# Performance work log

Measured on AMD Instinct MI355X. Metric: run time of the kernel, lower is better.

Reference implementation:

```python
import math
import jax
import jax.numpy as jnp
from jax import lax
import numpy as np


D_MODEL = 1024
BATCH = 2
SEQ = 16384
DEPTH = 2
DEC_BATCH = 16
DEC_SEQ = 2048

PLE_DIM = 256
D_FF = 2816
ROPE_THETA = 10000.0
NORM_EPS = 1e-6
Q_BLOCK = 128
N_BRANCH = 4
BRANCH_WIDTH = 256
NEG_BIG = -1e30

MLA_HEADS = 4
MLA_Q_RANK = 256
MLA_KV_RANK = 128
MLA_NOPE = 64
MLA_ROPE = 32
MLA_V = 64

DIFF_HEADS = 4
DIFF_HD = 32
DIFF_VD = 2 * DIFF_HD
DIFF_QK = 2 * DIFF_HEADS * DIFF_HD
DIFF_V_COLS = DIFF_HEADS * DIFF_VD

DN_HEADS = 4
DN_DK = 64
DN_DV = 64
DN_CONV = 5
DN_CHUNK = 64
DN_QKV = DN_HEADS * (2 * DN_DK + DN_DV)

DIL_GROUPS = ((128, 1), (512, 4), (2048, 16))
DIL_HEADS = 4
DIL_HD = 64
DIL_COLS = len(DIL_GROUPS) * DIL_HEADS * DIL_HD

IN_SIZES = (MLA_Q_RANK, MLA_KV_RANK, MLA_ROPE,
            DIFF_QK, DIFF_QK, DIFF_V_COLS,
            DN_QKV, DN_HEADS, DN_HEADS, DN_HEADS, DN_HEADS, DN_HEADS * DN_DV,
            DIL_COLS, DIL_COLS, DIL_COLS)
IN_COLS = sum(IN_SIZES)


def rmsnorm(x, g):
    xf = x.astype(jnp.float32)
    y = xf * lax.rsqrt(jnp.mean(xf * xf, axis=-1, keepdims=True) + NORM_EPS)
    return (y * g.astype(jnp.float32)).astype(x.dtype)


def l2norm(x):
    return x * lax.rsqrt(jnp.sum(x * x, axis=-1, keepdims=True) + NORM_EPS)


def swiglu(x, w1, w3, w2):
    return (jax.nn.silu(x @ w1) * (x @ w3)) @ w2


def rope(x):
    S, d = x.shape[1], x.shape[-1]
    inv = ROPE_THETA ** (-jnp.arange(0, d, 2, dtype=jnp.float32) / d)
    ang = jnp.arange(S, dtype=jnp.float32)[:, None] * inv[None, :]
    cos = jnp.cos(ang)[None, :, None, :]
    sin = jnp.sin(ang)[None, :, None, :]
    xf = x.astype(jnp.float32)
    x1, x2 = xf[..., : d // 2], xf[..., d // 2:]
    return jnp.concatenate([x1 * cos - x2 * sin, x2 * cos + x1 * sin], axis=-1).astype(x.dtype)


def split_cols(t, sizes):
    offs = np.cumsum(sizes)[:-1].tolist()
    return jnp.split(t, offs, axis=-1)


def softmax_attention(q, k, v, scale):
    B, S, H, dk = q.shape
    nb = S // Q_BLOCK
    qb = jnp.moveaxis(q.reshape(B, nb, Q_BLOCK, H, dk), 1, 0)

    def block(qi):
        s = jnp.einsum('bqhd,bkhd->bhqk', qi, k, preferred_element_type=jnp.float32) * scale
        p = jax.nn.softmax(s, axis=-1).astype(v.dtype)
        return jnp.einsum('bhqk,bkhe->bqhe', p, v)

    o = lax.map(block, qb)
    return jnp.moveaxis(o, 0, 1).reshape(B, S, H, v.shape[-1])


def mla_mixer(c_q, c_kv, k_r, q_norm, kv_norm, w_uq, w_ukv):
    B, S, _ = c_q.shape
    q = (rmsnorm(c_q, q_norm) @ w_uq).reshape(B, S, MLA_HEADS, MLA_NOPE + MLA_ROPE)
    q = jnp.concatenate([q[..., :MLA_NOPE], rope(q[..., MLA_NOPE:])], axis=-1)
    kv = (rmsnorm(c_kv, kv_norm) @ w_ukv).reshape(B, S, MLA_HEADS, MLA_NOPE + MLA_V)
    k_nope, v = kv[..., :MLA_NOPE], kv[..., MLA_NOPE:]
    k_rope = rope(k_r[:, :, None, :])
    k = jnp.concatenate([k_nope, jnp.broadcast_to(k_rope, (B, S, MLA_HEADS, MLA_ROPE))], axis=-1)
    o = softmax_attention(q, k, v, (MLA_NOPE + MLA_ROPE) ** -0.5)
    return o.reshape(B, S, MLA_HEADS * MLA_V)


def diff_mixer(q, k, v, lam, subln, lambda_init):
    B, S, _ = q.shape
    H, d = DIFF_HEADS, DIFF_HD
    q = rope(q.reshape(B, S, 2 * H, d)).reshape(B, S, H, 2, d)
    k = rope(k.reshape(B, S, 2 * H, d)).reshape(B, S, H, 2, d)
    v = v.reshape(B, S, H, DIFF_VD)
    lf = lam.astype(jnp.float32)
    lambda_full = jnp.exp(jnp.sum(lf[0] * lf[1])) - jnp.exp(jnp.sum(lf[2] * lf[3])) + lambda_init
    nb = S // Q_BLOCK
    qb = jnp.moveaxis(q.reshape(B, nb, Q_BLOCK, H, 2, d), 1, 0)

    def block(qi):
        s = jnp.einsum('bqhmd,bkhmd->bhmqk', qi, k, preferred_element_type=jnp.float32) * d ** -0.5
        p = jax.nn.softmax(s, axis=-1)
        a = (p[:, :, 0] - lambda_full * p[:, :, 1]).astype(v.dtype)
        return jnp.einsum('bhqk,bkhe->bqhe', a, v)

    o = jnp.moveaxis(lax.map(block, qb), 0, 1).reshape(B, S, H, DIFF_VD)
    o = rmsnorm(o, subln) * (1.0 - lambda_init)
    return o.reshape(B, S, H * DIFF_VD)


def short_conv(x, w):
    K, C = w.shape
    pad = (K - 1) // 2
    return lax.conv_general_dilated(x, w[:, None, :].astype(x.dtype), window_strides=(1,),
                                    padding=[(pad, pad)], dimension_numbers=('NWC', 'WIO', 'NWC'),
                                    feature_group_count=C)


def gated_delta_chunked(q, k, v, beta, g):
    B, S, H, dk = q.shape
    dv = v.shape[-1]
    C = DN_CHUNK
    N = S // C

    def chunks(t):
        return jnp.swapaxes(t.reshape((B, N, C) + t.shape[2:]), 2, 3)

    qc, kc, vc, bc = chunks(q), chunks(k), chunks(v), chunks(beta)
    gc = jnp.cumsum(chunks(g), axis=-1)
    idx = jnp.arange(C)
    incl = idx[:, None] >= idx[None, :]
    strict = idx[:, None] > idx[None, :]
    decay = jnp.exp(jnp.where(incl, gc[..., :, None] - gc[..., None, :], -jnp.inf))
    kb = kc * bc[..., None]
    a_mat = jnp.where(strict, jnp.einsum('bnhid,bnhjd->bnhij', kb, kc) * decay, 0.0)
    t_mat = a_mat + jnp.eye(C, dtype=a_mat.dtype)
    rhs = jnp.concatenate([vc * bc[..., None], kb * jnp.exp(gc)[..., None]], axis=-1)
    sol = lax.linalg.triangular_solve(t_mat, rhs, left_side=True, lower=True, unit_diagonal=True)
    u, w = sol[..., :dv], sol[..., dv:]
    intra = jnp.einsum('bnhid,bnhjd->bnhij', qc, kc) * decay
    q_dec = qc * jnp.exp(gc)[..., None]
    k_dec = kc * jnp.exp(gc[..., -1:] - gc)[..., None]
    g_last = jnp.exp(gc[..., -1])

    def step(state, xs):
        u_i, w_i, q_i, k_i, a_i, gl = xs
        v_new = u_i - jnp.einsum('bhcd,bhde->bhce', w_i, state)
        o_i = jnp.einsum('bhcd,bhde->bhce', q_i, state) + jnp.einsum('bhij,bhje->bhie', a_i, v_new)
        state = state * gl[..., None, None] + jnp.einsum('bhcd,bhce->bhde', k_i, v_new)
        return state, o_i

    xs = tuple(jnp.moveaxis(t, 1, 0) for t in (u, w, q_dec, k_dec, intra, g_last))
    state0 = jnp.zeros((B, H, dk, dv), jnp.float32)
    _, o = lax.scan(step, state0, xs)
    return jnp.transpose(o, (1, 0, 3, 2, 4)).reshape(B, S, H, dv)


def deltanet_mixer(qkv, a_f, b_f, a_b, b_b, z, conv_w, a_log, dt_bias, out_norm):
    B, S, _ = qkv.shape
    H = DN_HEADS
    act = jax.nn.silu(short_conv(qkv, conv_w))
    q, k, v = jnp.split(act, [H * DN_DK, 2 * H * DN_DK], axis=-1)
    q = l2norm(q.reshape(B, S, H, DN_DK).astype(jnp.float32)) * DN_DK ** -0.5
    k = l2norm(k.reshape(B, S, H, DN_DK).astype(jnp.float32))
    v = v.reshape(B, S, H, DN_DV).astype(jnp.float32)
    al = a_log.astype(jnp.float32)
    dtb = dt_bias.astype(jnp.float32)
    beta_f = jax.nn.sigmoid(b_f.astype(jnp.float32))
    g_f = -jnp.exp(al[0]) * jax.nn.softplus(a_f.astype(jnp.float32) + dtb[0])
    beta_b = jax.nn.sigmoid(b_b.astype(jnp.float32))
    g_b = -jnp.exp(al[1]) * jax.nn.softplus(a_b.astype(jnp.float32) + dtb[1])
    flip = lambda t: jnp.flip(t, axis=1)
    o_f = gated_delta_chunked(q, k, v, beta_f, g_f)
    o_b = flip(gated_delta_chunked(flip(q), flip(k), flip(v), flip(beta_b), flip(g_b)))
    o = rmsnorm(o_f + o_b, out_norm) * jax.nn.silu(z.reshape(B, S, H, DN_DV).astype(jnp.float32))
    return o.reshape(B, S, H * DN_DV).astype(qkv.dtype)


def dilated_window_attention(q, k, v, dilation, radius):
    B, S, H, d = q.shape
    L = S // dilation
    blk = radius
    nb = -(-L // blk)
    Lp = nb * blk
    Bp = B * dilation

    def by_residue(t):
        return jnp.transpose(t.reshape(B, L, dilation, H, d), (0, 2, 1, 3, 4)).reshape(Bp, L, H, d)

    qr = jnp.pad(by_residue(q), ((0, 0), (0, Lp - L), (0, 0), (0, 0))).reshape(Bp, nb, blk, H, d)

    def windows(t):
        tb = jnp.pad(by_residue(t), ((0, 0), (blk, Lp - L + blk), (0, 0), (0, 0))).reshape(Bp, nb + 2, blk, H, d)
        return jnp.concatenate([tb[:, :-2], tb[:, 1:-1], tb[:, 2:]], axis=2)

    kw, vw = windows(k), windows(v)
    s = jnp.einsum('bnqhd,bnkhd->bnhqk', qr, kw, preferred_element_type=jnp.float32) * d ** -0.5
    bi = jnp.arange(nb)[:, None, None] * blk
    t_idx = bi + jnp.arange(blk)[None, :, None]
    u_idx = bi - blk + jnp.arange(3 * blk)[None, None, :]
    valid = (jnp.abs(u_idx - t_idx) <= radius) & (u_idx >= 0) & (u_idx < L)
    s = jnp.where(valid[None, :, None], s, NEG_BIG)
    m = jnp.max(s, axis=-1, keepdims=True)
    e = jnp.exp(s - m)
    den = jnp.sum(e, axis=-1, keepdims=True)
    o = jnp.einsum('bnhqk,bnkhd->bnqhd', (e / den).astype(vw.dtype), vw)
    lse = (m + jnp.log(den))[..., 0]
    o = o.reshape(Bp, Lp, H, d)[:, :L]
    o = jnp.transpose(o.reshape(B, dilation, L, H, d), (0, 2, 1, 3, 4)).reshape(B, S, H, d)
    lse = jnp.transpose(lse, (0, 1, 3, 2)).reshape(Bp, Lp, H)[:, :L]
    lse = jnp.transpose(lse.reshape(B, dilation, L, H), (0, 2, 1, 3)).reshape(B, S, H)
    return o, lse


def dilated_mixer(q, k, v):
    B, S, _ = q.shape
    G = len(DIL_GROUPS)
    q = rope(q.reshape(B, S, G * DIL_HEADS, DIL_HD)).reshape(B, S, G, DIL_HEADS, DIL_HD)
    k = rope(k.reshape(B, S, G * DIL_HEADS, DIL_HD)).reshape(B, S, G, DIL_HEADS, DIL_HD)
    v = v.reshape(B, S, G, DIL_HEADS, DIL_HD)
    outs, lses = [], []
    for gi, (window, dilation) in enumerate(DIL_GROUPS):
        o_g, lse_g = dilated_window_attention(q[:, :, gi], k[:, :, gi], v[:, :, gi], dilation,
                                              window // (2 * dilation))
        outs.append(o_g.astype(jnp.float32))
        lses.append(lse_g)
    alpha = jax.nn.softmax(jnp.stack(lses, axis=0), axis=0)
    o = jnp.sum(alpha[..., None] * jnp.stack(outs, axis=0), axis=0)
    return o.reshape(B, S, DIL_HEADS * DIL_HD).astype(q.dtype)


def encoder_layer(x, p_l, w, li):
    x = x + 0.5 * swiglu(rmsnorm(x, w['norm_ff1']), w['ff1_w1'], w['ff1_w3'], w['ff1_w2'])
    h = rmsnorm(x, w['norm_mix'])
    (cq, ckv, kr, bq, bk, bv, cqkv, caf, cbf, cab, cbb, cz, dq, dk, dv) = split_cols(h @ w['w_in'], IN_SIZES)
# ... rest of the reference not shown
```

## Files before the change

### kernel.hip

```cpp
#include <hip/hip_runtime.h>
#include <hip/hip_cooperative_groups.h>
#include <stdint.h>
#include <stdio.h>
namespace cg = cooperative_groups;

typedef unsigned short bf16_t;
using bf16x8 = __attribute__((ext_vector_type(8))) short;
using bf16x4 = __attribute__((ext_vector_type(4))) short;
using f32x16 = __attribute__((ext_vector_type(16))) float;
using f32x4 = __attribute__((ext_vector_type(4))) float;
using u32x4 = __attribute__((ext_vector_type(4))) unsigned;
using u32x2 = __attribute__((ext_vector_type(2))) unsigned;

#define DI __device__ __forceinline__
#define MFMA32(a, b, c) __builtin_amdgcn_mfma_f32_32x32x16_bf16((a), (b), (c), 0, 0, 0)
#define MFMA16(a, b, c) __builtin_amdgcn_mfma_f32_16x16x32_bf16((a), (b), (c), 0, 0, 0)

constexpr int TG = 32768;
constexpr int NPR = 4608;
constexpr float EPS = 1e-6f;
constexpr float LOG2E = 1.4426950408889634f;
constexpr float DEFER_THR = 8.f;
constexpr int C_CQ = 0, C_CKV = 256, C_BQ = 384, C_BK = 640, C_BV = 896, C_DNQKV = 1152, C_Z = 1920,
              C_DQ = 2176, C_DK = 2944, C_DV = 3712;
constexpr size_t MiB = 1048576;
constexpr size_t OFF_WB = 0, OFF_TAB = 57 * MiB, OFF_CNT = 63 * MiB, OFF_N = 64 * MiB, OFF_PR = 128 * MiB,
                 OFF_Q = 416 * MiB, OFF_K = 440 * MiB, OFF_V = 464 * MiB, OFF_AB = 480 * MiB, OFF_OD = 482 * MiB,
                 OFF_LSE = 530 * MiB, OFF_OF = 532 * MiB, OFF_OB = 548 * MiB, WS_NEED = 564 * MiB;
constexpr size_t W_FF1_1 = 0, W_FF1_3 = 2883584, W_FF1_2 = 5767168, W_IN = 8650752, W_UQ = 13369344,
                 W_UKV = 13467648, W_G = 13533184, W_B = 17727488, W_O = 18776064, W_FF2_1 = 19824640,
                 W_FF2_3 = 22708224, W_FF2_2 = 25591808, W_PG = 28475392, W_PP = 29523968;
constexpr size_t LDS_BYTES = 78336;

struct Params {
  const float* x_in[2];
  const float* p_in[2];
  const float *norm_ff1, *ff1_w1, *ff1_w3, *ff1_w2, *norm_mix, *w_in, *mla_q_norm, *mla_kv_norm, *mla_w_uq,
      *mla_w_ukv, *diff_lambda, *diff_subln, *dn_conv, *dn_a_log, *dn_dt_bias, *dn_out_norm, *w_branch, *w_gate,
      *w_out, *norm_ff2, *ff2_w1, *ff2_w3, *ff2_w2, *norm_ple, *ple_gate, *ple_proj, *norm_final;
  float* x;
  char* ws;
  long long big_ws;
};

typedef const __attribute__((address_space(4))) Params CParams;
DI CParams* launder(CParams* q) { asm volatile("" : "+s"(q)); return q; }

typedef __bf16 bf2_t __attribute__((ext_vector_type(2)));
typedef float f2_t __attribute__((ext_vector_type(2)));
DI bf16_t f2bf(float x) { return __builtin_bit_cast(bf16_t, (__bf16)x); }
DI float bf2f(bf16_t b) { return __uint_as_float(((unsigned)b) << 16); }
DI unsigned pack2(float a, float b) { f2_t v = {a, b}; return __builtin_bit_cast(unsigned, __builtin_convertvector(v, bf2_t)); }
DI float wave_sum(float v) {
#pragma unroll
  for (int o = 32; o > 0; o >>= 1) v += __shfl_xor(v, o);
  return v;
}
DI float sigmoidf_(float x) { return __builtin_amdgcn_rcpf(1.f + __expf(-x)); }
DI float siluf_(float x) { return x * __builtin_amdgcn_rcpf(1.f + __expf(-x)); }
DI float exp2_(float x) { return __builtin_amdgcn_exp2f(x); }
DI int opq() { int z; asm volatile("v_mov_b32 %0, 0" : "=v"(z)); return z; }
DI float xhalf_max(float v) {
  const auto r = __builtin_amdgcn_permlane32_swap(__float_as_uint(v), __float_as_uint(v), false, false);
  return fmaxf(__uint_as_float(r[0]), __uint_as_float(r[1]));
}
DI int crow(int r, int h2) { return (r & 3) + 8 * (r >> 2) + 4 * h2; }
DI bf16x8 pack8(float a0, float a1, float a2, float a3, float a4, float a5, float a6, float a7) {
  u32x4 u;
  u.x = pack2(a0, a1); u.y = pack2(a2, a3); u.z = pack2(a4, a5); u.w = pack2(a6, a7);
  return __builtin_bit_cast(bf16x8, u);
}
DI bf16x8 ld2x4(const bf16_t* p0, const bf16_t* p1) {
  u32x2 a = *(const u32x2*)p0, b = *(const u32x2*)p1;
  u32x4 u; u.x = a.x; u.y = a.y; u.z = b.x; u.w = b.y;
  return __builtin_bit_cast(bf16x8, u);
}
DI void store8bf(bf16_t* dst, const float* v) {
  u32x4 u; u.x = pack2(v[0], v[1]); u.y = pack2(v[2], v[3]); u.z = pack2(v[4], v[5]); u.w = pack2(v[6], v[7]);
  *(u32x4*)dst = u;
}

struct MatDesc { const float* src; bf16_t* dst; int K, ldsrc, Ndst, map; const float* rowscale; };

DI int map_col(int map, int n) {
  if (map == 0) return n;
  if (map == 1) {
    if (n < 384) return n;
    if (n < 1920) return n + 32;
    if (n < 4480) return n + 48;
    if (n < 4512) return n - 4480 + 384;
    if (n < 4528) return n - 4512 + 1952;
    return -1;
  }
  if (n < 256) return (n >> 6) * 96 + (n & 63);
  return ((n - 256) >> 5) * 96 + 64 + ((n - 256) & 31);
}

DI MatDesc get_mat(CParams& p, int l, int id) {
  bf16_t* wb = (bf16_t*)(p.ws + OFF_WB);
  MatDesc d; d.map = 0; d.rowscale = nullptr;
  const size_t FF = (size_t)1024 * 2816;
  switch (id) {
    case 0: d.src = p.ff1_w1 + l * FF; d.dst = wb + W_FF1_1; d.K = 1024; d.ldsrc = 2816; d.Ndst = 2816; break;
    case 1: d.src = p.ff1_w3 + l * FF; d.dst = wb + W_FF1_3; d.K = 1024; d.ldsrc = 2816; d.Ndst = 2816; break;
    case 2: d.src = p.ff1_w2 + l * FF; d.dst = wb + W_FF1_2; d.K = 2816; d.ldsrc = 1024; d.Ndst = 1024; break;
    case 3: d.src = p.w_in + (size_t)l * 1024 * 4528; d.dst = wb + W_IN; d.K = 1024; d.ldsrc = 4528; d.Ndst = 4608; d.map = 1; break;
    case 4: d.src = p.mla_w_uq + (size_t)l * 256 * 384; d.dst = wb + W_UQ; d.K = 256; d.ldsrc = 384; d.Ndst = 384; d.map = 2; d.rowscale = p.mla_q_norm + l * 256; break;
    case 5: d.src = p.mla_w_ukv + (size_t)l * 128 * 512; d.dst = wb + W_UKV; d.K = 128; d.ldsrc = 512; d.Ndst = 512; d.rowscale = p.mla_kv_norm + l * 128; break;
    case 6: case 7: case 8: case 9:
      d.src = p.w_gate + (size_t)(l * 4 + id - 6) * 1048576; d.dst = wb + W_G + (size_t)(id - 6) * 1048576; d.K = 1024; d.ldsrc = 1024; d.Ndst = 1024; break;
    case 10: case 11: case 12: case 13:
      d.src = p.w_branch + (size_t)(l * 4 + id - 10) * 262144; d.dst = wb + W_B + (size_t)(id - 10) * 262144; d.K = 256; d.ldsrc = 1024; d.Ndst = 1024; break;
    case 14: d.src = p.w_out + (size_t)l * 1048576; d.dst = wb + W_O; d.K = 1024; d.ldsrc = 1024; d.Ndst = 1024; break;
    case 15: d.src = p.ff2_w1 + l * FF; d.dst = wb + W_FF2_1; d.K = 1024; d.ldsrc = 2816; d.Ndst = 2816; break;
    case 16: d.src = p.ff2_w3 + l * FF; d.dst = wb + W_FF2_3; d.K = 1024; d.ldsrc = 2816; d.Ndst = 2816; break;
    case 17: d.src = p.ff2_w2 + l * FF; d.dst = wb + W_FF2_2; d.K = 2816; d.ldsrc = 1024; d.Ndst = 1024; break;
    case 18: d.src = p.ple_gate + (size_t)l * 1048576; d.dst = wb + W_PG; d.K = 1024; d.ldsrc = 1024; d.Ndst = 1024; break;
    default: d.src = p.ple_proj + (size_t)l * 262144; d.dst = wb + W_PP; d.K = 256; d.ldsrc = 1024; d.Ndst = 1024; break;
  }
  return d;
}

DI void phase_convert(CParams& p, int l, char* lds) {
  float* T = (float*)lds;
  const int tid = threadIdx.x + opq();
  for (int id = 0; id < 20; ++id) {
    MatDesc d = get_mat(p, l, id);
    const int nkt = d.K >> 6, nnt = d.Ndst >> 6, nt_all = nkt * nnt;
    for (int t = blockIdx.x; t < nt_all; t += gridDim.x) {
      const int kt = t / nnt, nt = t % nnt;
      __syncthreads();
      {
        const int nl = tid & 63;
        const int sc = map_col(d.map, nt * 64 + nl);
#pragma unroll 4
        for (int i = 0; i < 16; ++i) {
          const int kl = (tid >> 6) + 4 * i;
          const int k = kt * 64 + kl;
          float v = 0.f;
          if (sc >= 0) v = d.src[(size_t)k * d.ldsrc + sc];
          if (d.rowscale) v *= d.rowscale[k];
          T[kl * 65 + nl] = v;
        }
      }
      __syncthreads();
      {
        const int kl = tid & 63;
#pragma unroll 4
        for (int i = 0; i < 16; ++i) {
          const int nl = (tid >> 6) + 4 * i;
          d.dst[(size_t)(nt * 64 + nl) * d.K + kt * 64 + kl] = f2bf(T[kl * 65 + nl]);
        }
      }
    }
  }
}

DI void phase_init(CParams& p, char* lds) {
  const size_t gtid = (size_t)blockIdx.x * 256 + threadIdx.x + opq(), gn = (size_t)gridDim.x * 256;
  {
    float2* t32 = (float2*)(p.ws + OFF_TAB);
    float2* t64 = (float2*)(p.ws + OFF_TAB + 2 * MiB);
    for (size_t i = gtid; i < (size_t)16384 * 48; i += gn) {
      const int pos = (int)(i / 48), f = (int)(i % 48);
      float inv;
      if (f < 16) inv = exp2f(-(float)f * (13.287712379549449f / 16.f));
      else inv = exp2f(-(float)(f - 16) * (13.287712379549449f / 32.f));
      const float ang = (float)pos * inv;
      const double xd = (double)ang;
      const double n = rint(xd * 0.15915494309189535);
      const float rf = (float)(xd - n * 6.283185307179586);
      float2 cs; cs.x = __cosf(rf); cs.y = __sinf(rf);
      if (f < 16) t32[(size_t)pos * 16 + f] = cs; else t64[(size_t)pos * 32 + (f - 16)] = cs;
    }
  }
  if (blockIdx.x == 0) ((int*)(p.ws + OFF_CNT))[threadIdx.x] = 0;
  phase_convert(p, 0, lds);
}

DI void phase_norm(const float* __restrict__ x, const float* __restrict__ g, bf16_t* __restrict__ dst,
                           const float* __restrict__ psrc, bf16_t* __restrict__ pdst) {
  const int tidq = threadIdx.x + opq(); const int wave = tidq >> 6, lane = tidq & 63;
  for (int r = blockIdx.x * 4 + wave; r < TG; r += gridDim.x * 4) {
    const float4* xr = (const float4*)(x + (size_t)r * 1024);
    float4 v[4];
    float ss = 0.f;
#pragma unroll
    for (int i = 0; i < 4; ++i) { v[i] = xr[lane + 64 * i]; ss += v[i].x * v[i].x + v[i].y * v[i].y + v[i].z * v[i].z + v[i].w * v[i].w; }
    ss = wave_sum(ss);
    const float rs = rsqrtf(ss * (1.f / 1024.f) + EPS);
#pragma unroll
    for (int i = 0; i < 4; ++i) {
      const float4 gg = ((const float4*)g)[lane + 64 * i];
      u32x2 o; o.x = pack2(v[i].x * rs * gg.x, v[i].y * rs * gg.y); o.y = pack2(v[i].z * rs * gg.z, v[i].w * rs * gg.w);
      ((u32x2*)(dst + (size_t)r * 1024))[lane + 64 * i] = o;
    }
    if (psrc) {
      const float4 pv = ((const float4*)(psrc + (size_t)r * 256))[lane];
      u32x2 o; o.x = pack2(pv.x, pv.y); o.y = pack2(pv.z, pv.w);
      ((u32x2*)(pdst + (size_t)r * 256))[lane] = o;
    }
  }
}

DI void phase_final_norm(float* __restrict__ x, const float* __restrict__ g) {
  const int tidq = threadIdx.x + opq(); const int wave = tidq >> 6, lane = tidq & 63;
  for (int r = blockIdx.x * 4 + wave; r < 2 * TG; r += gridDim.x * 4) {
    float4* xr = (float4*)(x + (size_t)r * 1024);
    float4 v[4];
    float ss = 0.f;
#pragma unroll
    for (int i = 0; i < 4; ++i) { v[i] = xr[lane + 64 * i]; ss += v[i].x * v[i].x + v[i].y * v[i].y + v[i].z * v[i].z + v[i].w * v[i].w; }
    ss = wave_sum(ss);
    const float rs = rsqrtf(ss * (1.f / 1024.f) + EPS);
#pragma unroll
    for (int i = 0; i < 4; ++i) {
      const float4 gg = ((const float4*)g)[lane + 64 * i];
      float4 o; o.x = v[i].x * rs * gg.x; o.y = v[i].y * rs * gg.y; o.z = v[i].z * rs * gg.z; o.w = v[i].w * rs * gg.w;
      xr[lane + 64 * i] = o;
    }
  }
}

template <int NI, int NB, bool SWAP = false>
DI void gemm_main(f32x16 (&acc0)[2][NI], f32x16 (&acc1)[2][NI], const bf16_t* __restrict__ A, int lda,
                  const bf16_t* __restrict__ B0, const bf16_t* __restrict__ B1, int ldb, int K, char* lds) {
  const int tid = threadIdx.x + opq(), lane = tid & 63, w = tid >> 6, wm = w >> 1, wn = w & 1, l31 = lane & 31, h2 = lane >> 5;
  bf16_t* As = (bf16_t*)lds;
  bf16_t* B0s = As + 128 * 72;
  bf16_t* B1s = B0s + 64 * NI * 72;
  const int lr = tid >> 3, lc = (tid & 7) * 8;
  u32x4 ra[4], rb0[2 * NI], rb1[2 * NI];
  const bf16_t* ap = A + (size_t)lr * lda + lc;
  const bf16_t* bp0 = B0 + (size_t)lr * ldb + lc;
  const bf16_t* bp1 = (NB == 2) ? (B1 + (size_t)lr * ldb + lc) : B0;
#pragma unroll
  for (int i = 0; i < 4; ++i) ra[i] = *(const u32x4*)(ap + (size_t)(32 * i) * lda);
#pragma unroll
  for (int i = 0; i < 2 * NI; ++i) {
    rb0[i] = *(const u32x4*)(bp0 + (size_t)(32 * i) * ldb);
    if (NB == 2) rb1[i] = *(const u32x4*)(bp1 + (size_t)(32 * i) * ldb);
  }
  for (int k0 = 0; k0 < K; k0 += 64) {
    __syncthreads();
#pragma unroll
    for (int i = 0; i < 4; ++i) *(u32x4*)(As + (lr + 32 * i) * 72 + lc) = ra[i];
#pragma unroll
    for (int i = 0; i < 2 * NI; ++i) {
      *(u32x4*)(B0s + (lr + 32 * i) * 72 + lc) = rb0[i];
      if (NB == 2) *(u32x4*)(B1s + (lr + 32 * i) * 72 + lc) = rb1[i];
    }
    if (k0 + 64 < K) {
      const int kn = k0 + 64;
#pragma unroll
      for (int i = 0; i < 4; ++i) ra[i] = *(const u32x4*)(ap + (size_t)(32 * i) * lda + kn);
#pragma unroll
      for (int i = 0; i < 2 * NI; ++i) {
        rb0[i] = *(const u32x4*)(bp0 + (size_t)(32 * i) * ldb + kn);
        if (NB == 2) rb1[i] = *(const u32x4*)(bp1 + (size_t)(32 * i) * ldb + kn);
      }
    }
    __syncthreads();
    __builtin_amdgcn_s_setprio(1);
#pragma unroll
    for (int ks = 0; ks < 4; ++ks) {
      bf16x8 af[2], bf0[NI], bf1[NI];
#pragma unroll
      for (int mi = 0; mi < 2; ++mi) af[mi] = *(const bf16x8*)(As + (64 * wm + 32 * mi + l31) * 72 + 16 * ks + 8 * h2);
#pragma unroll
      for (int ni = 0; ni < NI; ++ni) {
        bf0[ni] = *(const bf16x8*)(B0s + (32 * NI * wn + 32 * ni + l31) * 72 + 16 * ks + 8 * h2);
        if (NB == 2) bf1[ni] = *(const bf16x8*)(B1s + (32 * NI * wn + 32 * ni + l31) * 72 + 16 * ks + 8 * h2);
      }
#pragma unroll
      for (int mi = 0; mi < 2; ++mi)
#pragma unroll
        for (int ni = 0; ni < NI; ++ni) {
          acc0[mi][ni] = SWAP ? MFMA32(bf0[ni], af[mi], acc0[mi][ni]) : MFMA32(af[mi], bf0[ni], acc0[mi][ni]);
          if (NB == 2) acc1[mi][ni] = SWAP ? MFMA32(bf1[ni], af[mi], acc1[mi][ni]) : MFMA32(af[mi], bf1[ni], acc1[mi][ni]);
        }
    }
    __builtin_amdgcn_s_setprio(0);
  }
}

template <int NI>
DI void zero_acc(f32x16 (&a)[2][NI]) {
#pragma unroll
  for (int mi = 0; mi < 2; ++mi)
#pragma unroll
    for (int ni = 0; ni < NI; ++ni)
#pragma unroll
      for (int r = 0; r < 16; ++r) a[mi][ni][r] = 0.f;
}

#define EPI_VARS const int tid = threadIdx.x + opq(), lane = tid & 63, w = tid >> 6, wm = w >> 1, wn = w & 1, l31 = lane & 31, h2 = lane >> 5; (void)tid; (void)lane; (void)w
#define EPI_BEGIN(NI_) _Pragma("unroll") for (int mi = 0; mi < 2; ++mi) _Pragma("unroll") for (int ni = 0; ni < NI_; ++ni) _Pragma("unroll") for (int r = 0; r < 16; ++r) { \
    const int row = 64 * wm + 32 * mi + crow(r, h2); const int col = 32 * NI_ * wn + 32 * ni + l31;
#define EPI_END }

DI bool xcd_tile(int iter, int MT, int NT, int& mt, int& nt) {
  const int x = blockIdx.x & 7, lb = blockIdx.x >> 3, nb = gridDim.x >> 3;
  if (NT == 8) {
    const int j = lb + iter * nb;
    if (lb >= nb || j >= MT) return false;
    mt = (x & 1) * (MT >> 1) + (j >> 1);
    nt = 2 * (x >> 1) + (j & 1);
    return true;
  }
  const int full = NT >> 3, rem = NT & 7;
  const int per_full = full * MT, rem_tot = rem * MT;
  const int r0 = (rem_tot * x) >> 3, r1 = (rem_tot * (x + 1)) >> 3;
  const int j = lb + iter * nb;
  if (lb >= nb || j >= per_full + (r1 - r0)) return false;
  if (j < per_full) { mt = j / full; nt = x * full + j % full; }
  else { const int u = r0 + (j - per_full); nt = 8 * full + u / MT; mt = u % MT; }
  return true;
}

DI void phase_ffn_a(const bf16_t* __restrict__ Nb, const bf16_t* __restrict__ W1, const bf16_t* __restrict__ W3,
                            bf16_t* __restrict__ H, char* lds) {
  EPI_VARS;
  for (int iter = 0;; ++iter) {
    int mt, nt;
    if (!xcd_tile(iter, 256, 22, mt, nt)) break;
    f32x16 a0[2][2], a1[2][2];
    zero_acc<2>(a0); zero_acc<2>(a1);
    gemm_main<2, 2, true>(a0, a1, Nb + (size_t)mt * 128 * 1024, 1024, W1 + (size_t)nt * 128 * 1024, W3 + (size_t)nt * 128 * 1024, 1024, 1024, lds);
#pragma unroll
    for (int mi = 0; mi < 2; ++mi)
#pragma unroll
      for (int ni = 0; ni < 2; ++ni) {
        bf16_t* hp = H + (size_t)(mt * 128 + 64 * wm + 32 * mi + l31) * 2816 + nt * 128 + 64 * wn + 32 * ni + 4 * h2;
#pragma unroll
        for (int g = 0; g < 4; ++g) {
          u32x2 o;
          o.x = pack2(siluf_(a0[mi][ni][4 * g]) * a1[mi][ni][4 * g], siluf_(a0[mi][ni][4 * g + 1]) * a1[mi][ni][4 * g + 1]);
          o.y = pack2(siluf_(a0[mi][ni][4 * g + 2]) * a1[mi][ni][4 * g + 2], siluf_(a0[mi][ni][4 * g + 3]) * a1[mi][ni][4 * g + 3]);
          *(u32x2*)(hp + 8 * g) = o;
        }
      }
  }
}

DI void phase_gemm_resid(const bf16_t* __restrict__ A, int K, const bf16_t* __restrict__ Bt, const float* xsrc, float* x,
                                 float scale, char* lds) {
  EPI_VARS;
  for (int iter = 0;; ++iter) {
    int mt, nt;
    if (!xcd_tile(iter, 256, 4, mt, nt)) break;
    f32x16 a0[2][4];
    zero_acc<4>(a0);
    gemm_main<4, 1, true>(a0, a0, A + (size_t)mt * 128 * K, K, Bt + (size_t)nt * 256 * K, nullptr, K, K, lds);
#pragma unroll
    for (int mi = 0; mi < 2; ++mi)
#pragma unroll
      for (int ni = 0; ni < 4; ++ni) {
        float4 xs[4];
        const size_t base = (size_t)(mt * 128 + 64 * wm + 32 * mi + l31) * 1024 + nt * 256 + 128 * wn + 32 * ni + 4 * h2;
#pragma unroll
        for (int g = 0; g < 4; ++g) xs[g] = *(const float4*)(xsrc + base + 8 * g);
#pragma unroll
        for (int g = 0; g < 4; ++g) {
          float4 o;
          o.x = xs[g].x + scale * a0[mi][ni][4 * g];
          o.y = xs[g].y + scale * a0[mi][ni][4 * g + 1];
          o.z = xs[g].z + scale * a0[mi][ni][4 * g + 2];
          o.w = xs[g].w + scale * a0[mi][ni][4 * g + 3];
          *(float4*)(x + base + 8 * g) = o;
        }
      }
  }
}

DI void phase_ple(const bf16_t* __restrict__ Nb, const bf16_t* __restrict__ PB, const bf16_t* __restrict__ PG,
                          const bf16_t* __restrict__ PP, float* __restrict__ x, char* lds) {
  EPI_VARS;
  for (int iter = 0;; ++iter) {
    int mt, nt;
    if (!xcd_tile(iter, 256, 8, mt, nt)) break;
    f32x16 a0[2][2], a1[2][2];
    zero_acc<2>(a0); zero_acc<2>(a1);
    gemm_main<2, 1, true>(a0, a0, Nb + (size_t)mt * 128 * 1024, 1024, PG + (size_t)nt * 128 * 1024, nullptr, 1024, 1024, lds);
    gemm_main<2, 1, true>(a1, a1, PB + (size_t)mt * 128 * 256, 256, PP + (size_t)nt * 128 * 256, nullptr, 256, 256, lds);
#pragma unroll
    for (int mi = 0; mi < 2; ++mi)
#pragma unroll
      for (int ni = 0; ni < 2; ++ni) {
        float* xp = x + (size_t)(mt * 128 + 64 * wm + 32 * mi + l31) * 1024 + nt * 128 + 64 * wn + 32 * ni + 4 * h2;
        float4 xs[4];
#pragma unroll
        for (int g = 0; g < 4; ++g) xs[g] = *(const float4*)(xp + 8 * g);
#pragma unroll
        for (int g = 0; g < 4; ++g) {
          float4 o;
          o.x = xs[g].x + sigmoidf_(a0[mi][ni][4 * g]) * a1[mi][ni][4 * g];
          o.y = xs[g].y + sigmoidf_(a0[mi][ni][4 * g + 1]) * a1[mi][ni][4 * g + 1];
          o.z = xs[g].z + sigmoidf_(a0[mi][ni][4 * g + 2]) * a1[mi][ni][4 * g + 2];
          o.w = xs[g].w + sigmoidf_(a0[mi][ni][4 * g + 3]) * a1[mi][ni][4 * g + 3];
          *(float4*)(xp + 8 * g) = o;
        }
      }
  }
}

DI void phase_merge(const bf16_t* __restrict__ Np, const bf16_t* __restrict__ Y, const bf16_t* __restrict__ WG,
                            const bf16_t* __restrict__ WB, bf16_t* __restrict__ M, char* lds) {
  EPI_VARS;
  for (int iter = 0;; ++iter) {
    int mt, nt;
    if (!xcd_tile(iter, 256, 8, mt, nt)) break;
    f32x16 am[2][2];
    zero_acc<2>(am);
#pragma unroll 1
    for (int n = 0; n < 4; ++n) {
      unsigned sg[2][2][8];
      {
        f32x16 ag[2][2];
        zero_acc<2>(ag);
        gemm_main<2, 1, true>(ag, ag, Np + (size_t)mt * 128 * 1024, 1024, WG + (size_t)n * 1048576 + (size_t)nt * 128 * 1024, nullptr, 1024, 1024, lds);
#pragma unroll
        for (int mi = 0; mi < 2; ++mi)
#pragma unroll
          for (int ni = 0; ni < 2; ++ni)
#pragma unroll
            for (int r = 0; r < 8; ++r) sg[mi][ni][r] = pack2(sigmoidf_(ag[mi][ni][2 * r]), sigmoidf_(ag[mi][ni][2 * r + 1]));
      }
      f32x16 ab[2][2];
      zero_acc<2>(ab);
      gemm_main<2, 1, true>(ab, ab, Y + (size_t)mt * 128 * 1024 + n * 256, 1024, WB + (size_t)n * 262144 + (size_t)nt * 128 * 256, nullptr, 256, 256, lds);
#pragma unroll
      for (int mi = 0; mi < 2; ++mi)
#pragma unroll
        for (int ni = 0; ni < 2; ++ni)
#pragma unroll
          for (int r = 0; r < 8; ++r) {
            am[mi][ni][2 * r] += __uint_as_float(sg[mi][ni][r] << 16) * ab[mi][ni][2 * r];
            am[mi][ni][2 * r + 1] += __uint_as_float(sg[mi][ni][r] & 0xffff0000u) * ab[mi][ni][2 * r + 1];
          }
    }
#pragma unroll
    for (int mi = 0; mi < 2; ++mi)
#pragma unroll
      for (int ni = 0; ni < 2; ++ni) {
        bf16_t* mp = M + (size_t)(mt * 128 + 64 * wm + 32 * mi + l31) * 1024 + nt * 128 + 64 * wn + 32 * ni + 4 * h2;
#pragma unroll
        for (int g = 0; g < 4; ++g) {
          u32x2 o;
          o.x = pack2(am[mi][ni][4 * g], am[mi][ni][4 * g + 1]);
          o.y = pack2(am[mi][ni][4 * g + 2], am[mi][ni][4 * g + 3]);
          *(u32x2*)(mp + 8 * g) = o;
        }
      }
  }
}

DI void rope32_out(const float* c, const float2* tab, float sc, float* o) {
#pragma unroll
  for (int i = 0; i < 16; ++i) {
    const float2 cs = tab[i];
    const float a = c[i], b = c[16 + i];
    o[i] = (a * cs.x - b * cs.y) * sc;
    o[16 + i] = (b * cs.x + a * cs.y) * sc;
  }
}

DI void phase_proj(CParams& p, const bf16_t* __restrict__ Nb, const bf16_t* __restrict__ WIN, int S, char* lds) {
  EPI_VARS;
  bf16_t* PR = (bf16_t*)(p.ws + OFF_PR);
  float* AB = (float*)(p.ws + OFF_AB);
  const float2* t32 = (const float2*)(p.ws + OFF_TAB);
  const float2* t64 = (const float2*)(p.ws + OFF_TAB + 2 * MiB);
  float* Ct = (float*)lds;
  for (int iter = 0;; ++iter) {
    int mt, nt2;
    if (!xcd_tile(iter, 256, 18, mt, nt2)) break;
    f32x16 a0[2][4];
    zero_acc<4>(a0);
    gemm_main<4, 1>(a0, a0, Nb + (size_t)mt * 128 * 1024, 1024, WIN + (size_t)nt2 * 256 * 1024, nullptr, 1024, 1024, lds);
   for (int hv = 0; hv < 2; ++hv) {
    const int nt = 2 * nt2 + hv;
    __syncthreads();
    if (wn == hv) {
#pragma unroll
      for (int mi = 0; mi < 2; ++mi)
#pragma unroll
        for (int ni = 0; ni < 4; ++ni)
#pragma unroll
          for (int r = 0; r < 16; ++r) Ct[(64 * wm + 32 * mi + crow(r, h2)) * 132 + 32 * ni + l31] = a0[mi][ni][r];
    }
    __syncthreads();
    const int erow = tid >> 1, half = tid & 1;
    const int tok = mt * 128 + erow, pos = tok & (S - 1);
    const float* cr = Ct + erow * 132 + 64 * half;
    bf16_t* dst = PR + (size_t)tok * NPR + nt * 128 + 64 * half;
    int type = 0; float sc = 1.f;
    if (nt == 3 || nt == 4) { type = 1; sc = 0.17677669529663687f * LOG2E; }
    else if (nt == 5 || nt == 6) { type = 1; }
    else if (nt >= 17 && nt <= 22) { type = 2; sc = 0.125f * LOG2E; }
    else if (nt >= 23 && nt <= 28) { type = 2; }
    else if (nt == 35) type = 3;
    if (type == 0) {
#pragma unroll
      for (int j = 0; j < 8; ++j) store8bf(dst + 8 * j, cr + 8 * j);
    } else if (type == 1) {
#pragma unroll
      for (int hh = 0; hh < 2; ++hh) {
        float o[32];
        rope32_out(cr + 32 * hh, t32 + (size_t)pos * 16, sc, o);
#pragma unroll
        for (int j = 0; j < 4; ++j) store8bf(dst + 32 * hh + 8 * j, o + 8 * j);
      }
    } else if (type == 2) {
      const float2* tab = t64 + (size_t)pos * 32;
#pragma unroll
      for (int j = 0; j < 4; ++j) {
        float lo[8], hi[8];
#pragma unroll
        for (int e = 0; e < 8; ++e) {
          const float2 cs = tab[8 * j + e];
          const float a = cr[8 * j + e], b = cr[32 + 8 * j + e];
          lo[e] = (a * cs.x - b * cs.y) * sc;
          hi[e] = (b * cs.x + a * cs.y) * sc;
        }
        store8bf(dst + 8 * j, lo);
        store8bf(dst + 32 + 8 * j, hi);
      }
    } else {
      if (half == 0) {
        float o[32];
        rope32_out(cr, t32 + (size_t)pos * 16, 1.f, o);
#pragma unroll
        for (int j = 0; j < 4; ++j) store8bf(dst + 8 * j, o + 8 * j);
      } else {
        const float* c2 = Ct + erow * 132 + 32;
#pragma unroll
        for (int j = 0; j < 4; ++j) {
          float4 v; v.x = c2[4 * j]; v.y = c2[4 * j + 1]; v.z = c2[4 * j + 2]; v.w = c2[4 * j + 3];
          ((float4*)(AB + (size_t)tok * 16))[j] = v;
        }
      }
    }
   }
  }
}

DI void mla_up_tile(CParams& p, int mt, int j, int S, char* lds) {
  EPI_VARS;
  const bf16_t* PR = (const bf16_t*)(p.ws + OFF_PR);
  const bf16_t* wb = (const bf16_t*)(p.ws + OFF_WB);
  bf16_t* Qb = (bf16_t*)(p.ws + OFF_Q);
  bf16_t* Kb = (bf16_t*)(p.ws + OFF_K);
  bf16_t* Vb = (bf16_t*)(p.ws + OFF_V);
  const float2* t32 = (const float2*)(p.ws + OFF_TAB);
  float* Ct = (float*)lds;
  float* rst = (float*)(lds + 67584);
  const bool isq = j < 3;
  const int K = isq ? 256 : 128;
  const int nt = isq ? j : j - 3;
  const bf16_t* A = PR + (size_t)mt * 128 * NPR + (isq ? C_CQ : C_CKV);
  const bf16_t* B = wb + (isq ? W_UQ : W_UKV) + (size_t)nt * 128 * K;
  const int erow = tid >> 1, half = tid & 1;
  {
    const bf16_t* ar = A + (size_t)erow * NPR + half * (K / 2);
    float ss = 0.f;
    for (int c = 0; c < K / 16; ++c) {
      const u32x4 u = *(const u32x4*)(ar + 8 * c);
      const unsigned uu[4] = {u.x, u.y, u.z, u.w};
#pragma unroll
      for (int e = 0; e < 4; ++e) {
        const float lo = __uint_as_float(uu[e] << 16), hi = __uint_as_float(uu[e] & 0xffff0000u);
        ss += lo * lo + hi * hi;
      }
    }
    ss += __shfl_xor(ss, 1);
    if (half == 0) rst[erow] = rsqrtf(ss / (float)K + EPS);
  }
  f32x16 a0[2][2];
  zero_acc<2>(a0);
  gemm_main<2, 1>(a0, a0, A, NPR, B, nullptr, K, K, lds);
  __syncthreads();
  EPI_BEGIN(2)
    Ct[row * 132 + col] = a0[mi][ni][r];
  EPI_END
  __syncthreads();
  const int tok = mt * 128 + erow, pos = tok & (S - 1);
  const float rs = rst[erow];
  const float* cr = Ct + erow * 132 + 64 * half;
  if (isq) {
    const float sc = rs * 0.10206207261596577f * LOG2E;
    if (nt < 2) {
      bf16_t* dst = Qb + ((size_t)tok * 4 + 2 * nt + half) * 96;
#pragma unroll
      for (int jj = 0; jj < 8; ++jj) {
        float o[8];
#pragma unroll
        for (int e = 0; e < 8; ++e) o[e] = cr[8 * jj + e] * sc;
        store8bf(dst + 8 * jj, o);
      }
    } else {
#pragma unroll
      for (int hh = 0; hh < 2; ++hh) {
        float o[32];
        rope32_out(cr + 32 * hh, t32 + (size_t)pos * 16, sc, o);
        bf16_t* dst = Qb + ((size_t)tok * 4 + 2 * half + hh) * 96 + 64;
#pragma unroll
        for (int jj = 0; jj < 4; ++jj) store8bf(dst + 8 * jj, o + 8 * jj);
      }
    }
  } else {
    bf16_t* dst = half == 0 ? (Kb + ((size_t)tok * 4 + nt) * 96) : (Vb + ((size_t)tok * 4 + nt) * 64);
#pragma unroll
    for (int jj = 0; jj < 8; ++jj) {
      float o[8];
#pragma unroll
      for (int e = 0; e < 8; ++e) o[e] = cr[8 * jj + e] * rs;
      store8bf(dst + 8 * jj, o);
    }
    if (half == 0) {
      const u32x4* src = (const u32x4*)(PR + (size_t)tok * NPR + 4480);
#pragma unroll
      for (int jj = 0; jj < 4; ++jj) ((u32x4*)(dst + 64))[jj] = src[jj];
    }
  }
}

typedef short s16x4_t __attribute__((ext_vector_type(4)));
DI bf16x8 tr_pair(const bf16_t* p0, const bf16_t* p1) {
  const s16x4_t lo = __builtin_amdgcn_ds_read_tr16_b64_v4i16((__attribute__((address_space(3))) s16x4_t*)p0);
  const s16x4_t hi = __builtin_amdgcn_ds_read_tr16_b64_v4i16((__attribute__((address_space(3))) s16x4_t*)p1);
  return __builtin_shufflevector(lo, hi, 0, 1, 2, 3, 4, 5, 6, 7);
}

template <int DK, bool BAND>
DI void flash_loop(f32x16 (&O)[2], float& m, float& l, const bf16_t* __restrict__ qrow, const bf16_t* __restrict__ kbase,
                   size_t kstride, const bf16_t* __restrict__ vbase, size_t vstride, int ntiles, int tq, int u0, int L,
                   char* lds) {
  const int tid = threadIdx.x + opq(), lane = tid & 63, l31 = lane & 31, h2 = lane >> 5;
  constexpr int KR = DK + 8, KCH = DK / 8, KN = 64 * KCH / 256;
  constexpr int STAGE = 64 * KR * 2 + 64 * 72 * 2;
  bf16x8 qf[DK / 16];
#pragma unroll
  for (int ks = 0; ks < DK / 16; ++ks) qf[ks] = *(const bf16x8*)(qrow + 16 * ks + 8 * h2);
  u32x4 rkA[KN], rvA[2], rkB[KN], rvB[2];
  auto gload = [&](int kt, u32x4 (&rk)[KN], u32x4 (&rv)[2]) {
#pragma unroll
    for (int i = 0; i < KN; ++i) {
      const int ci = tid + 256 * i, row = ci / KCH, c = ci % KCH;
      int rr = u0 + 64 * kt + row;
      if (BAND) rr = min(max(rr, 0), L - 1);
      rk[i] = *(const u32x4*)(kbase + (size_t)rr * kstride + c * 8);
    }
#pragma unroll
    for (int i = 0; i < 2; ++i) {
      const int ci = tid + 256 * i, row = ci >> 3, c = ci & 7;
      int rr = u0 + 64 * kt + row;
      if (BAND) rr = min(max(rr, 0), L - 1);
      rv[i] = *(const u32x4*)(vbase + (size_t)rr * vstride + c * 8);
    }
  };
  auto swrite = [&](int st, const u32x4 (&rk)[KN], const u32x4 (&rv)[2]) {
    bf16_t* Ks = (bf16_t*)(lds + st * STAGE);
// ... 968 lines not shown
```

Before: 18.51 ms.

## Pre-swizzle output-projection weights into MFMA fragment layout and load B directly to registers

Weights for the ff1/ff2 down projections and W_out are repacked during conversion into a per-32-column, per-16-K fragment-ordered layout. A new GEMM main loop for the residual-add projections loads these B fragments straight from global memory into registers with one-step prefetch, staging only A through double-buffered LDS. Each wave now owns 128 rows by 64 columns instead of a 2x2 wave split. The aim is to cut LDS traffic and synchronization for B, at the cost of higher register pressure and uncached global fragment reads per wave.

```diff
diff --git a/kernel.hip b/kernel.hip
--- a/kernel.hip
+++ b/kernel.hip
@@ -80,7 +80,7 @@
   *(u32x4*)dst = u;
 }
 
-struct MatDesc { const float* src; bf16_t* dst; int K, ldsrc, Ndst, map; const float* rowscale; };
+struct MatDesc { const float* src; bf16_t* dst; int K, ldsrc, Ndst, map; const float* rowscale; int frag; };
 
 DI int map_col(int map, int n) {
   if (map == 0) return n;
@@ -98,7 +98,7 @@
 
 DI MatDesc get_mat(CParams& p, int l, int id) {
   bf16_t* wb = (bf16_t*)(p.ws + OFF_WB);
-  MatDesc d; d.map = 0; d.rowscale = nullptr;
+  MatDesc d; d.map = 0; d.rowscale = nullptr; d.frag = (id == 2 || id == 14 || id == 17) ? 1 : 0;
   const size_t FF = (size_t)1024 * 2816;
   switch (id) {
     case 0: d.src = p.ff1_w1 + l * FF; d.dst = wb + W_FF1_1; d.K = 1024; d.ldsrc = 2816; d.Ndst = 2816; break;
@@ -144,7 +144,18 @@
         }
       }
       __syncthreads();
-      {
+      if (d.frag) {
+#pragma unroll
+        for (int i = 0; i < 2; ++i) {
+          const int ci = tid + 256 * i, nl = ci & 63, c8 = ci >> 6;
+          float v[8];
+#pragma unroll
+          for (int e = 0; e < 8; ++e) v[e] = T[(8 * c8 + e) * 65 + nl];
+          const int n = nt * 64 + nl, k = kt * 64 + 8 * c8;
+          const size_t off = (((size_t)(n >> 5) * (d.K >> 4) + (k >> 4)) * 64 + ((k >> 3) & 1) * 32 + (n & 31)) * 8;
+          store8bf(d.dst + off, v);
+        }
+      } else {
         const int kl = tid & 63;
 #pragma unroll 4
         for (int i = 0; i < 16; ++i) {
@@ -284,6 +295,63 @@
   }
 }
 
+DI void gemm_main_bd(f32x16 (&acc)[4][2], const bf16_t* __restrict__ A, int lda, const bf16_t* __restrict__ Bf, int n0,
+                     int K, char* lds) {
+  const int tid = threadIdx.x + opq(), lane = tid & 63, w = tid >> 6, l31 = lane & 31, h2 = lane >> 5;
+  bf16_t* As0 = (bf16_t*)lds;
+  const int lr = tid >> 3, lc = (tid & 7) * 8;
+  const int KS = K >> 4, nsteps = K >> 6;
+  u32x4 ra[4];
+  const bf16_t* ap = A + (size_t)lr * lda + lc;
+  const bf16_t* bq0 = Bf + ((size_t)((n0 >> 5) + 2 * w) * KS) * 512 + lane * 8;
+  const bf16_t* bq1 = bq0 + (size_t)KS * 512;
+  bf16x8 bc[2][4], bn[2][4];
+#pragma unroll
+  for (int i = 0; i < 4; ++i) ra[i] = *(const u32x4*)(ap + (size_t)(32 * i) * lda);
+#pragma unroll
+  for (int ks = 0; ks < 4; ++ks) { bn[0][ks] = *(const bf16x8*)(bq0 + ks * 512); bn[1][ks] = *(const bf16x8*)(bq1 + ks * 512); }
+  __syncthreads();
+#pragma unroll
+  for (int i = 0; i < 4; ++i) *(u32x4*)(As0 + (lr + 32 * i) * 72 + lc) = ra[i];
+  if (nsteps > 1) {
+#pragma unroll
+    for (int i = 0; i < 4; ++i) ra[i] = *(const u32x4*)(ap + (size_t)(32 * i) * lda + 64);
+  }
+  __syncthreads();
+  for (int k = 0; k < nsteps; ++k) {
+    const bf16_t* As = As0 + (k & 1) * (128 * 72);
+    bf16_t* Aw = As0 + ((k + 1) & 1) * (128 * 72);
+#pragma unroll
+    for (int ks = 0; ks < 4; ++ks) { bc[0][ks] = bn[0][ks]; bc[1][ks] = bn[1][ks]; }
+    if (k + 1 < nsteps) {
+#pragma unroll
+      for (int ks = 0; ks < 4; ++ks) {
+        bn[0][ks] = *(const bf16x8*)(bq0 + (size_t)(4 * (k + 1) + ks) * 512);
+        bn[1][ks] = *(const bf16x8*)(bq1 + (size_t)(4 * (k + 1) + ks) * 512);
+      }
+#pragma unroll
+      for (int i = 0; i < 4; ++i) *(u32x4*)(Aw + (lr + 32 * i) * 72 + lc) = ra[i];
+      if (k + 2 < nsteps) {
+#pragma unroll
+        for (int i = 0; i < 4; ++i) ra[i] = *(const u32x4*)(ap + (size_t)(32 * i) * lda + (size_t)(k + 2) * 64);
+      }
+    }
+    __builtin_amdgcn_s_setprio(1);
+#pragma unroll
+    for (int ks = 0; ks < 4; ++ks) {
+      bf16x8 af[4];
+#pragma unroll
+      for (int mi = 0; mi < 4; ++mi) af[mi] = *(const bf16x8*)(As + (32 * mi + l31) * 72 + 16 * ks + 8 * h2);
+#pragma unroll
+      for (int mi = 0; mi < 4; ++mi)
+#pragma unroll
+        for (int ni = 0; ni < 2; ++ni) acc[mi][ni] = MFMA32(bc[ni][ks], af[mi], acc[mi][ni]);
+    }
+    __builtin_amdgcn_s_setprio(0);
+    __syncthreads();
+  }
+}
+
 template <int NI>
 DI void zero_acc(f32x16 (&a)[2][NI]) {
 #pragma unroll
@@ -343,21 +411,26 @@
   }
 }
 
-DI void phase_gemm_resid(const bf16_t* __restrict__ A, int K, const bf16_t* __restrict__ Bt, const float* xsrc, float* x,
-                                 float scale, char* lds) {
-  EPI_VARS;
+DI void phase_gemm_resid(const bf16_t* __restrict__ A, int K, const bf16_t* __restrict__ Bf, const float* xsrc, float* x,
+                         float scale, char* lds) {
+  const int tid = threadIdx.x + opq(), lane = tid & 63, w = tid >> 6, l31 = lane & 31, h2 = lane >> 5;
   for (int iter = 0;; ++iter) {
     int mt, nt;
     if (!xcd_tile(iter, 256, 4, mt, nt)) break;
-    f32x16 a0[2][4];
-    zero_acc<4>(a0);
-    gemm_main<4, 1, true>(a0, a0, A + (size_t)mt * 128 * K, K, Bt + (size_t)nt * 256 * K, nullptr, K, K, lds);
-#pragma unroll
-    for (int mi = 0; mi < 2; ++mi)
-#pragma unroll
-      for (int ni = 0; ni < 4; ++ni) {
+    f32x16 a0[4][2];
+#pragma unroll
+    for (int mi = 0; mi < 4; ++mi)
+#pragma unroll
+      for (int ni = 0; ni < 2; ++ni)
+#pragma unroll
+        for (int r = 0; r < 16; ++r) a0[mi][ni][r] = 0.f;
+    gemm_main_bd(a0, A + (size_t)mt * 128 * K, K, Bf, nt * 256, K, lds);
+#pragma unroll
+    for (int mi = 0; mi < 4; ++mi)
+#pragma unroll
+      for (int ni = 0; ni < 2; ++ni) {
         float4 xs[4];
-        const size_t base = (size_t)(mt * 128 + 64 * wm + 32 * mi + l31) * 1024 + nt * 256 + 128 * wn + 32 * ni + 4 * h2;
+        const size_t base = (size_t)(mt * 128 + 32 * mi + l31) * 1024 + nt * 256 + 64 * w + 32 * ni + 4 * h2;
 #pragma unroll
         for (int g = 0; g < 4; ++g) xs[g] = *(const float4*)(xsrc + base + 8 * g);
 #pragma unroll
```

New measurement: 18.45 ms. No clear change (-0.3%).
